# Optimization experiments

Hardware: AMD Instinct MI355X
Metric: run time of the kernel (lower is better)

Reference implementation:

```python
"""Hybrid bidirectional encoder block (1 layer) with sandwich RMSNorm.

h   = x + RMSNorm_post_mix( W_out( sigmoid(g_A) * W_oA(A(xn)) + sigmoid(g_B) * W_oB(B(xn)) ) ),  xn = RMSNorm_pre_mix(x)
out = h + RMSNorm_post_mlp( W2( relu(RMSNorm_pre_mlp(h) W1)^2 ) )

A: LongNet-style dilated sliding-window attention, 3 head groups with (window, dilation)
   = (128,1), (512,4), (2048,16), centred windows, keys gathered by stride, partial rotary
   (first quarter of head dims, theta 500000); group outputs combined per position with
   weights proportional to their softmax denominators.
B: DeepSeek-V3 multi-head latent attention (low-rank q and kv latents, decoupled rotary key),
   dense bidirectional, swept in 128-query blocks.
One combined input projection (A q/k/v, B q-latent / kv-latent / rotary key, both gates).

Inputs: x (BATCH, SEQ, D_MODEL) float32 plus weights.  Output: (BATCH, SEQ, D_MODEL).
"""
import jax, jax.numpy as jnp
from jax import lax

D_MODEL = 1024
BATCH = 2
SEQ = 8192
DEPTH = 1

EPS = 1e-6
A_HEAD_DIM = 64
A_HEADS_PER_GROUP = 4
A_GROUPS = ((128, 1), (512, 4), (2048, 16))
A_HEADS = A_HEADS_PER_GROUP * len(A_GROUPS)
A_WIDTH = A_HEADS * A_HEAD_DIM
A_OUT = A_HEADS_PER_GROUP * A_HEAD_DIM
A_ROT_DIM = A_HEAD_DIM // 4
A_ROPE_THETA = 500000.0
B_HEADS = 8
B_NOPE = 64
B_ROPE = 32
B_QK = B_NOPE + B_ROPE
B_V = 64
B_Q_RANK = 512
B_KV_RANK = 256
B_ROPE_THETA = 10000.0
B_BLOCK = 128
B_OUT = B_HEADS * B_V
D_FF = 4 * D_MODEL
IN_A = 3 * A_WIDTH
IN_B = B_Q_RANK + B_KV_RANK + B_ROPE
IN_G = 2 * D_MODEL
IN_TOTAL = IN_A + IN_B + IN_G


def rms_norm(x, g):
    xf = x.astype(jnp.float32)
    y = xf * lax.rsqrt(jnp.mean(xf * xf, axis=-1, keepdims=True) + EPS)
    return (y * g.astype(jnp.float32)).astype(x.dtype)


def rotary(x, pos, theta, rot_dim):
    half = rot_dim // 2
    inv = jnp.float32(theta) ** (-(jnp.arange(half, dtype=jnp.float32) * 2.0 / rot_dim))
    ang = pos.astype(jnp.float32)[:, None] * inv[None, :]
    cos = jnp.cos(ang)[:, None, :]
    sin = jnp.sin(ang)[:, None, :]
    xr = x[..., :rot_dim].astype(jnp.float32)
    x1, x2 = xr[..., :half], xr[..., half:]
    rot = jnp.concatenate([x1 * cos - x2 * sin, x2 * cos + x1 * sin], axis=-1).astype(x.dtype)
    return jnp.concatenate([rot, x[..., rot_dim:]], axis=-1)


def banded_attention(q, k, v, radius):
    """Centred window attention |i-j| <= radius on independent sequences.
    q,k,v: (N, L, H, D). Returns output (N, L, H, D) and log-denominator (N, L, H)."""
    N, L, H, D = q.shape
    C = radius
    nb = -(-L // C)
    Lp = nb * C
    qb = jnp.pad(q, ((0, 0), (0, Lp - L), (0, 0), (0, 0))).reshape(N, nb, C, H, D)
    pad_kv = ((0, 0), (C, Lp - L + C), (0, 0), (0, 0))
    kp = jnp.pad(k, pad_kv).reshape(N, nb + 2, C, H, D)
    vp = jnp.pad(v, pad_kv).reshape(N, nb + 2, C, H, D)
    kb = jnp.concatenate([kp[:, :-2], kp[:, 1:-1], kp[:, 2:]], axis=2)
    vb = jnp.concatenate([vp[:, :-2], vp[:, 1:-1], vp[:, 2:]], axis=2)
    q_idx = jnp.arange(nb)[:, None] * C + jnp.arange(C)[None, :]
    k_idx = jnp.arange(nb)[:, None] * C - C + jnp.arange(3 * C)[None, :]
    dist = q_idx[:, :, None] - k_idx[:, None, :]
    valid = (jnp.abs(dist) <= radius) & (k_idx[:, None, :] >= 0) & (k_idx[:, None, :] < L)
    s = jnp.einsum('nbqhd,nbkhd->nbhqk', qb, kb).astype(jnp.float32) * (D ** -0.5)
    s = jnp.where(valid[None, :, None], s, -jnp.inf)
    m = jnp.max(s, axis=-1, keepdims=True)
    p = jnp.exp(s - m)
    l = jnp.sum(p, axis=-1, keepdims=True)
    o = jnp.einsum('nbhqk,nbkhd->nbqhd', (p / l).astype(v.dtype), vb)
    lse = (m + jnp.log(l))[..., 0]
    o = o.reshape(N, Lp, H, D)[:, :L]
    lse = lse.transpose(0, 1, 3, 2).reshape(N, Lp, H)[:, :L]
    return o, lse


def dilated_group(q, k, v, window, dilation):
    """Each query attends to offsets 0, +-d, +-2d, ... up to +-window/2 (keys gathered by stride).
    q,k,v: (B, S, H, D)."""
    B, S, H, D = q.shape
    L = S // dilation
    radius = window // (2 * dilation)

    def to_sub(t):
        return t.reshape(B, L, dilation, H, D).transpose(0, 2, 1, 3, 4).reshape(B * dilation, L, H, D)

    o, lse = banded_attention(to_sub(q), to_sub(k), to_sub(v), radius)
    o = o.reshape(B, dilation, L, H, D).transpose(0, 2, 1, 3, 4).reshape(B, S, H, D)
    lse = lse.reshape(B, dilation, L, H).transpose(0, 2, 1, 3).reshape(B, S, H)
    return o, lse


def mixer_dilated(qkv, pos):
    B, S, _ = qkv.shape
    q, k, v = jnp.split(qkv, 3, axis=-1)
    q = rotary(q.reshape(B, S, A_HEADS, A_HEAD_DIM), pos, A_ROPE_THETA, A_ROT_DIM)
    k = rotary(k.reshape(B, S, A_HEADS, A_HEAD_DIM), pos, A_ROPE_THETA, A_ROT_DIM)
    v = v.reshape(B, S, A_HEADS, A_HEAD_DIM)
    outs, lses = [], []
    for g, (window, dilation) in enumerate(A_GROUPS):
        hs = slice(g * A_HEADS_PER_GROUP, (g + 1) * A_HEADS_PER_GROUP)
        o, lse = dilated_group(q[:, :, hs], k[:, :, hs], v[:, :, hs], window, dilation)
        outs.append(o)
        lses.append(lse)
    o = jnp.stack(outs, axis=0)
    w = jax.nn.softmax(jnp.stack(lses, axis=0), axis=0)
    o = jnp.sum(w[..., None].astype(o.dtype) * o, axis=0)
    return o.reshape(B, S, A_OUT)


def mixer_mla(q_c, kv_c, k_pe, pos, q_norm, w_uq, kv_norm, w_ukv):
    B, S, _ = q_c.shape
    q = (rms_norm(q_c, q_norm) @ w_uq).reshape(B, S, B_HEADS, B_QK)
    q = jnp.concatenate([q[..., :B_NOPE], rotary(q[..., B_NOPE:], pos, B_ROPE_THETA, B_ROPE)], axis=-1)
    kv = (rms_norm(kv_c, kv_norm) @ w_ukv).reshape(B, S, B_HEADS, B_NOPE + B_V)
    k_nope, v = kv[..., :B_NOPE], kv[..., B_NOPE:]
    k_pe = rotary(k_pe[:, :, None, :], pos, B_ROPE_THETA, B_ROPE)
    k = jnp.concatenate([k_nope, jnp.broadcast_to(k_pe, (B, S, B_HEADS, B_ROPE))], axis=-1)
    k = k.transpose(0, 2, 1, 3)
    v = v.transpose(0, 2, 1, 3)
    nb = S // B_BLOCK
    q_blocks = q.transpose(0, 2, 1, 3).reshape(B, B_HEADS, nb, B_BLOCK, B_QK).transpose(2, 0, 1, 3, 4)
    scale = B_QK ** -0.5

    def block(qb):
        s = jnp.einsum('bhqd,bhkd->bhqk', qb, k).astype(jnp.float32) * scale
        p = jax.nn.softmax(s, axis=-1)
        return jnp.einsum('bhqk,bhkd->bhqd', p.astype(v.dtype), v)

    o = lax.map(block, q_blocks)
    return o.transpose(1, 0, 3, 2, 4).reshape(B, S, B_OUT)


def setup_inputs(seed: int = 0) -> dict:
    key = jax.random.key(seed)
    ks = jax.random.split(key, 18)
    f = jnp.float32

    def w(k, shape):
        return jax.random.normal(k, shape, f) * (shape[0] ** -0.5)

    def gain(k, n):
        return 1.0 + 0.05 * jax.random.normal(k, (n,), f)

    return {
        "x": jax.random.normal(ks[0], (BATCH, SEQ, D_MODEL), f),
        "norm_mix_pre": gain(ks[1], D_MODEL),
        "w_in": w(ks[2], (D_MODEL, IN_TOTAL)),
        "b_gate": 0.02 * jax.random.normal(ks[3], (IN_G,), f),
        "mla_q_norm": gain(ks[4], B_Q_RANK),
        "mla_w_uq": w(ks[5], (B_Q_RANK, B_HEADS * B_QK)),
        "mla_kv_norm": gain(ks[6], B_KV_RANK),
        "mla_w_ukv": w(ks[7], (B_KV_RANK, B_HEADS * (B_NOPE + B_V))),
        "w_o_a": w(ks[8], (A_OUT, D_MODEL)),
        "w_o_b": w(ks[9], (B_OUT, D_MODEL)),
        "w_out": w(ks[10], (D_MODEL, D_MODEL)),
        "norm_mix_post": gain(ks[11], D_MODEL),
        "norm_mlp_pre": gain(ks[12], D_MODEL),
        "w_ff1": w(ks[13], (D_MODEL, D_FF)),
        "w_ff2": w(ks[14], (D_FF, D_MODEL)),
        "norm_mlp_post": gain(ks[15], D_MODEL),
    }


def reference(x, norm_mix_pre, w_in, b_gate, mla_q_norm, mla_w_uq, mla_kv_norm, mla_w_ukv,
              w_o_a, w_o_b, w_out, norm_mix_post, norm_mlp_pre, w_ff1, w_ff2, norm_mlp_post):
    B, S, D = x.shape
    pos = jnp.arange(S, dtype=jnp.int32)
    h = x
    for _ in range(DEPTH):
        xn = rms_norm(h, norm_mix_pre)
        proj = xn @ w_in
        qkv_a = proj[..., :IN_A]
        q_c = proj[..., IN_A:IN_A + B_Q_RANK]
        kv_c = proj[..., IN_A + B_Q_RANK:IN_A + B_Q_RANK + B_KV_RANK]
        k_pe = proj[..., IN_A + B_Q_RANK + B_KV_RANK:IN_A + IN_B]
        gates = jax.nn.sigmoid(proj[..., IN_A + IN_B:] + b_gate)
        g_a, g_b = gates[..., :D_MODEL], gates[..., D_MODEL:]
        o_a = mixer_dilated(qkv_a, pos) @ w_o_a
        o_b = mixer_mla(q_c, kv_c, k_pe, pos, mla_q_norm, mla_w_uq, mla_kv_norm, mla_w_ukv) @ w_o_b
        mix = (g_a * o_a + g_b * o_b) @ w_out
        h = h + rms_norm(mix, norm_mix_post)
        hn = rms_norm(h, norm_mlp_pre)
        ff = jnp.square(jax.nn.relu(hn @ w_ff1)) @ w_ff2
        h = h + rms_norm(ff, norm_mlp_post)
    return h
```

## Files before the change

kernel.hip:

```cpp
#include <hip/hip_runtime.h>
#include <hip/hip_bf16.h>
#include <cstdio>
#include <cstdint>
#include <cmath>

#ifndef MK_N_LAUNCHES
#define MK_N_LAUNCHES 1
#endif

#define LAS __attribute__((address_space(3)))
#define GAS __attribute__((address_space(1)))
typedef unsigned short bf16_t;
typedef short bf16x8 __attribute__((ext_vector_type(8)));
typedef short s16x4 __attribute__((ext_vector_type(4)));
typedef float f32x4 __attribute__((ext_vector_type(4)));
typedef float f32x16 __attribute__((ext_vector_type(16)));
typedef unsigned u32x4 __attribute__((ext_vector_type(4)));
typedef unsigned u32x2 __attribute__((ext_vector_type(2)));
typedef float f32x2_t __attribute__((ext_vector_type(2)));
typedef __bf16 bf16x2_t __attribute__((ext_vector_type(2)));

constexpr int SEQ = 8192, NB = 2, M = NB * SEQ, DM = 1024, FF = 4096;
constexpr int IN_TOTAL = 5152;
constexpr int NPROJ = 5376;
// ... 196 lines not shown
#define PG8_MMA(ai, bj, At, Bt) do { __builtin_amdgcn_s_setprio(1); _Pragma("unroll") for (int m = 0; m < 4; ++m) _Pragma("unroll") for (int n = 0; n < 2; ++n) _Pragma("unroll") for (int k = 0; k < 2; ++k) \
        acc[ai][bj][m][n] = __builtin_amdgcn_mfma_f32_16x16x32_bf16(Bt[n][k], At[m][k], acc[ai][bj][m][n], 0, 0, 0); __builtin_amdgcn_s_setprio(0); } while (0)
#define PG8_WAIT_V(n) asm volatile("s_waitcnt vmcnt(" #n ")" ::: "memory")
#define PG8_WAIT_L(n) asm volatile("s_waitcnt lgkmcnt(" #n ")" ::: "memory")
#define PG8_BAR __builtin_amdgcn_s_barrier()
#define PG8_SCHED __builtin_amdgcn_sched_barrier(0)
    Unit cur, nxt; int ui = 0;
    if (!S.next(0, cur)) return;
    f32x4 acc[2][2][4][2];
#pragma unroll
    for (int a = 0; a < 2; ++a)
#pragma unroll
        for (int b = 0; b < 2; ++b)
#pragma unroll
            for (int m = 0; m < 4; ++m)
#pragma unroll
                for (int n = 0; n < 2; ++n) acc[a][b][m][n] = (f32x4){0.f, 0.f, 0.f, 0.f};
    bf16x8 At[4][2], B0[2][2], B1[2][2];
    const char* cA = (const char*)g.A + (size_t)cur.pm * tstepA; const char* cB = (const char*)g.Bt + (size_t)cur.pn * tstepB;
    PG8_STAGE(PG8_SB(0, 0), cB, voffB); PG8_STAGE(PG8_SB(0, 1), cB + hstepB, voffB); PG8_STAGE(PG8_SA(0, 0), cA, voffA); PG8_STAGE(PG8_SA(0, 1), cA + hstepA, voffA);
    if (wr == 1) PG8_BAR;
    PG8_WAIT_V(2); PG8_BAR;
    PG8_STAGE(PG8_SB(1, 0), cB + kstep, voffB); PG8_STAGE(PG8_SA(1, 0), cA + kstep, voffA); PG8_STAGE(PG8_SB(1, 1), cB + hstepB + kstep, voffB);
    PG8_WAIT_V(6); PG8_BAR;
    for (;;) {
        const bool has_next = S.next(ui + 1, nxt);
        const char* nA = has_next ? (const char*)g.A + (size_t)nxt.pm * tstepA : cA; const char* nB = has_next ? (const char*)g.Bt + (size_t)nxt.pn * tstepB : cB;
        for (int t = 0; t < nt; t += 2) {
            const bool last = (t == nt - 2);
            const char* a1 = cA + (size_t)(t + 1) * kstep;
            const char* a2 = last ? nA : cA + (size_t)(t + 2) * kstep; const char* b2 = last ? nB : cB + (size_t)(t + 2) * kstep;
            const char* a3 = a2 + kstep; const char* b3 = b2 + kstep;
            PG8_LDB(B0, 0, 0); PG8_LDB(B1, 0, 1); PG8_SCHED; PG8_LDA(At, 0, 0); PG8_STAGE(PG8_SA(1, 1), a1 + hstepA, voffA);
            PG8_WAIT_V(8); PG8_WAIT_L(0); PG8_BAR; PG8_MMA(0, 0, At, B0); PG8_MMA(0, 1, At, B1); PG8_BAR; PG8_SCHED;
            PG8_LDA(At, 0, 1); PG8_STAGE(PG8_SB(0, 0), b2, voffB); PG8_STAGE(PG8_SB(0, 1), b2 + hstepB, voffB); PG8_STAGE(PG8_SA(0, 0), a2, voffA);
            PG8_WAIT_V(8); PG8_WAIT_L(0); PG8_BAR; PG8_MMA(1, 0, At, B0); PG8_MMA(1, 1, At, B1); PG8_BAR; PG8_SCHED;
            PG8_LDB(B0, 1, 0); PG8_LDB(B1, 1, 1); PG8_SCHED; PG8_LDA(At, 1, 0); PG8_STAGE(PG8_SA(0, 1), a2 + hstepA, voffA);
            PG8_WAIT_V(8); PG8_WAIT_L(0); PG8_BAR; PG8_MMA(0, 0, At, B0); PG8_MMA(0, 1, At, B1); PG8_BAR; PG8_SCHED;
            PG8_LDA(At, 1, 1); PG8_STAGE(PG8_SB(1, 0), b3, voffB); PG8_STAGE(PG8_SB(1, 1), b3 + hstepB, voffB); PG8_STAGE(PG8_SA(1, 0), a3, voffA);
            PG8_WAIT_V(8); PG8_WAIT_L(0); PG8_BAR; PG8_MMA(1, 0, At, B0); PG8_MMA(1, 1, At, B1); PG8_BAR; PG8_SCHED;
        }
        if (wr == 0) PG8_BAR;
        E(acc, cur, wr, wc, fr, fq);
        if (!has_next) break;
#pragma unroll
        for (int a = 0; a < 2; ++a)
#pragma unroll
            for (int b = 0; b < 2; ++b)
#pragma unroll
                for (int m = 0; m < 4; ++m)
#pragma unroll
                    for (int n = 0; n < 2; ++n) acc[a][b][m][n] = (f32x4){0.f, 0.f, 0.f, 0.f};
        cur = nxt; cA = nA; cB = nB; ++ui;
        if (wr == 1) PG8_BAR;
    }
    PG8_WAIT_V(0);
    PG8_BAR;
#undef PG8_SA
#undef PG8_SB
#undef PG8_STAGE
#undef PG8_LDA
#undef PG8_LDB
#undef PG8_MMA
#undef PG8_WAIT_V
#undef PG8_WAIT_L
#undef PG8_BAR
#undef PG8_SCHED
}
}

namespace att {
typedef LAS const char* lds_cptr;
typedef short v4i16_t __attribute__((ext_vector_type(4)));
__device__ __forceinline__ int crow(int r, int hi) { return (r & 3) + 8 * (r >> 2) + 4 * hi; }
__device__ __forceinline__ void glds16(const void* gsrc, unsigned lds_dst) { unsigned keep;
    asm volatile("s_mov_b32 %0, m0\n\ts_mov_b32 m0, %2\n\ts_nop 0\n\tglobal_load_lds_dwordx4 %1, off\n\ts_mov_b32 m0, %0" : "=&s"(keep) : "v"(gsrc), "s"(lds_dst) : "memory"); }
__device__ __forceinline__ unsigned cvtpk(float lo, float hi) { return pg8::cvt_pk_bf16(lo, hi); }
__device__ __forceinline__ s16x4 vtr(lds_cptr p) { return __builtin_bit_cast(s16x4, __builtin_amdgcn_ds_read_tr16_b64_v4i16((LAS v4i16_t*)p)); }
__device__ __forceinline__ float halfmax(float m) { auto rr = __builtin_amdgcn_permlane32_swap(__float_as_uint(m), __float_as_uint(m), false, false); return fmaxf(__uint_as_float(rr[0]), __uint_as_float(rr[1])); }
__device__ __forceinline__ float halfsum(float m) { auto rr = __builtin_amdgcn_permlane32_swap(__float_as_uint(m), __float_as_uint(m), false, false); return __uint_as_float(rr[0]) + __uint_as_float(rr[1]); }
#define WAIT_BAR(N) asm volatile("s_waitcnt vmcnt(" #N ") lgkmcnt(0)\n\ts_barrier" ::: "memory")
#define VFRAG(lo, hi) (bf16x8){lo[0], lo[1], lo[2], lo[3], hi[0], hi[1], hi[2], hi[3]}

constexpr int NSLOT = 3, KSLOT = 12288, VSLOT = 8192;
constexpr int LDS_K = 0, LDS_V = NSLOT * KSLOT, LDS_OST = LDS_V + NSLOT * VSLOT, OST_W = 32 * 144, LDS_END = LDS_OST + 8 * OST_W;
static_assert(LDS_END <= 131072, "attention LDS");
constexpr float THRL = 8.f;

__device__ __forceinline__ void mla_unit(int b, int h, int qb, const bf16_t* MQ, const bf16_t* MKV, const bf16_t* KPE, bf16_t* MIX, LAS unsigned char* shm) {
    const int tid = threadIdx.x, lane = tid & 63, r32 = lane & 31, hi = lane >> 5; const int wid = __builtin_amdgcn_readfirstlane(tid >> 6);
    const long rowbase = (long)b * SEQ; const int q0 = qb * 256;
    const bf16_t* Qw = MQ + (rowbase + q0 + wid * 32) * LD_MQ + h * 96;
    const unsigned lds0 = (unsigned)(uintptr_t)shm;
    const bf16_t* ksrc0 = MKV + (rowbase + lane) * LD_MKV + h * 128 + wid * 8;
    const bf16_t* ksrc1 = KPE + (rowbase + lane) * LD_KPE + (wid & 3) * 8;
    const bf16_t* vsrc = MKV + (rowbase + 16 * (wid & 3) + (lane >> 2)) * LD_MKV + h * 128 + 64 + (wid >> 2) * 32 + (lane & 3) * 8;
    const unsigned kdst0 = lds0 + LDS_K + wid * 1024, kdst1 = lds0 + LDS_K + (8 + (wid & 3)) * 1024, vdst = lds0 + LDS_V + wid * 1024;
#define DMA_T(t, s) do { glds16(ksrc0 + (long)(t) * 64 * LD_MKV, (unsigned)__builtin_amdgcn_readfirstlane(kdst0 + (s) * KSLOT)); \
                         glds16(ksrc1 + (long)(t) * 64 * LD_KPE, (unsigned)__builtin_amdgcn_readfirstlane(kdst1 + (s) * KSLOT)); \
                         glds16(vsrc + (long)(t) * 64 * LD_MKV, (unsigned)__builtin_amdgcn_readfirstlane(vdst + (s) * VSLOT)); } while (0)
    const lds_cptr shm3 = (lds_cptr)shm;
    const lds_cptr kp0 = shm3 + LDS_K + hi * 1024 + r32 * 16;
    const lds_cptr vp0 = shm3 + LDS_V + ((lane >> 4) & 1) * 32 + (lane & 3) * 8 + (4 * hi + ((lane & 15) >> 2)) * 64;
    constexpr int NT = SEQ / 64;
    DMA_T(0, 0); DMA_T(1, 1);
    bf16x8 qr[6];
#pragma unroll
    for (int d0 = 0; d0 < 6; ++d0) qr[d0] = *(const bf16x8*)(Qw + (long)r32 * LD_MQ + d0 * 16 + hi * 8);
    float mhat = 0.f, l_reg = 0.f; f32x16 o[2]; o[0] = f32x16{}; o[1] = f32x16{}; f32x16 negm = f32x16{};
    int sl = 0;
#pragma unroll 1
    for (int t = 0; t < NT; ++t) {
        if (t + 1 < NT) WAIT_BAR(3); else WAIT_BAR(0);
        { int s2 = sl + 2; if (s2 >= 3) s2 -= 3; if (t + 2 < NT) DMA_T(t + 2, s2); }
        f32x16 C0 = negm, C1 = negm;
        const lds_cptr kp = kp0 + sl * KSLOT;
#pragma unroll
        for (int d0 = 0; d0 < 6; ++d0) {
            const bf16x8 k0 = *(const LAS bf16x8*)(kp + d0 * 2048), k1 = *(const LAS bf16x8*)(kp + d0 * 2048 + 512);
            C0 = __builtin_amdgcn_mfma_f32_32x32x16_bf16(k0, qr[d0], C0, 0, 0, 0);
            C1 = __builtin_amdgcn_mfma_f32_32x32x16_bf16(k1, qr[d0], C1, 0, 0, 0);
        }
        float rm = fmaxf(C0[0], C1[0]);
#pragma unroll
        for (int r = 1; r < 16; ++r) rm = fmaxf(rm, fmaxf(C0[r], C1[r]));
        rm = halfmax(rm);
        if (t == 0 || __any(rm > THRL)) {
            const float dl = (t == 0) ? rm : fmaxf(rm, 0.f);
            mhat += dl;
#pragma unroll
            for (int r = 0; r < 16; ++r) { C0[r] -= dl; C1[r] -= dl; negm[r] = -mhat; }
            if (t > 0) { const float f = __builtin_amdgcn_exp2f(-dl); l_reg *= f;
#pragma unroll
                for (int r = 0; r < 16; ++r) { o[0][r] *= f; o[1][r] *= f; } }
        }
        float sacc = 0.f;
#pragma unroll
        for (int r = 0; r < 16; ++r) { C0[r] = __builtin_amdgcn_exp2f(C0[r]); C1[r] = __builtin_amdgcn_exp2f(C1[r]); sacc += C0[r] + C1[r]; }
        l_reg += sacc;
        u32x4 pw[4];
#pragma unroll
        for (int k = 0; k < 4; ++k) { pw[0][k] = cvtpk(C0[2 * k], C0[2 * k + 1]); pw[1][k] = cvtpk(C0[8 + 2 * k], C0[9 + 2 * k]); pw[2][k] = cvtpk(C1[2 * k], C1[2 * k + 1]); pw[3][k] = cvtpk(C1[8 + 2 * k], C1[9 + 2 * k]); }
        const lds_cptr vp = vp0 + sl * VSLOT;
#pragma unroll
        for (int d0 = 0; d0 < 2; ++d0)
#pragma unroll
            for (int ks = 0; ks < 4; ++ks) {
                const s16x4 lo = vtr(vp + d0 * 4096 + ks * 1024), hh = vtr(vp + d0 * 4096 + ks * 1024 + 512);
                o[d0] = __builtin_amdgcn_mfma_f32_32x32x16_bf16(VFRAG(lo, hh), __builtin_bit_cast(bf16x8, pw[ks]), o[d0], 0, 0, 0);
            }
        sl = (sl == 2) ? 0 : sl + 1;
    }
    l_reg = halfsum(l_reg);
    const float inv = 1.0f / l_reg;
    LAS unsigned char* stg = shm + LDS_OST + wid * OST_W;
#pragma unroll
    for (int d0 = 0; d0 < 2; ++d0)
#pragma unroll
        for (int rq = 0; rq < 4; ++rq) {
            u32x2 w; w.x = cvtpk(o[d0][4 * rq] * inv, o[d0][4 * rq + 1] * inv); w.y = cvtpk(o[d0][4 * rq + 2] * inv, o[d0][4 * rq + 3] * inv);
            *(LAS u32x2*)(stg + r32 * 144 + (32 * d0 + 8 * rq + 4 * hi) * 2) = w;
        }
    asm volatile("s_waitcnt lgkmcnt(0)" ::: "memory");
    bf16_t* Ow = MIX + (rowbase + q0 + wid * 32) * LD_MIX + 256 + h * 64;
#pragma unroll
    for (int i = 0; i < 4; ++i) { const int id = i * 64 + lane, row = id >> 3, ch = id & 7; const u32x4 v = *(const LAS u32x4*)(stg + row * 144 + ch * 16); *(u32x4*)(Ow + (long)row * LD_MIX + ch * 8) = v; }
    asm volatile("s_waitcnt lgkmcnt(0)\n\ts_barrier" ::: "memory");
#undef DMA_T
}

__device__ __forceinline__ void dil_task(int b, int hg, int c5, int r, const bf16_t* QKVA, bf16_t* MIX, LAS unsigned char* vl) {
    const int lane = threadIdx.x & 63, r32 = lane & 31, hi = lane >> 5;
    const long rowb = (long)b * SEQ;
    const int tq = 512 * c5 + r + 16 * r32;
    float m = -1e30f, l = 0.f; f32x16 o[2]; o[0] = f32x16{}; o[1] = f32x16{};
    const lds_cptr vp = (lds_cptr)vl + ((lane >> 4) & 1) * 32 + (lane & 3) * 8 + (4 * hi + ((lane & 15) >> 2)) * 64;
#pragma unroll 1
    for (int g = 0; g < 3; ++g) {
        const int sh = 2 * g, d = 1 << sh, sq = 16 >> sh, L = SEQ >> sh, nblk = (g == 0) ? 20 : (g == 1 ? 8 : 5), head = 4 * g + hg;
        const int rho = r & (d - 1), lq0 = (512 * c5 + r - rho) >> sh, lk0 = lq0 - 64, lq = lq0 + sq * r32;
        const bf16_t* Kb = QKVA + 768 + head * 64 + hi * 8;
        const bf16_t* Vb = QKVA + 1536 + head * 64;
        bf16x8 qf[4];
#pragma unroll
        for (int d0 = 0; d0 < 4; ++d0) qf[d0] = *(const bf16x8*)(QKVA + (rowb + tq) * LD_QKVA + head * 64 + d0 * 16 + hi * 8);
        bf16x8 kf[4]; u32x4 vv[4];
#define DIL_LOAD(kb) do { int lk = lk0 + 32 * (kb) + r32; lk = lk < 0 ? 0 : (lk > L - 1 ? L - 1 : lk); const bf16_t* kr = Kb + (rowb + (long)lk * d + rho) * LD_QKVA; \
            _Pragma("unroll") for (int d0 = 0; d0 < 4; ++d0) kf[d0] = *(const bf16x8*)(kr + d0 * 16); \
            _Pragma("unroll") for (int ii = 0; ii < 4; ++ii) { const int id = ii * 64 + lane, key = id >> 3, c8 = id & 7; int lv = lk0 + 32 * (kb) + key; lv = lv < 0 ? 0 : (lv > L - 1 ? L - 1 : lv); \
                vv[ii] = *(const u32x4*)(Vb + (rowb + (long)lv * d + rho) * LD_QKVA + c8 * 8); } } while (0)
        DIL_LOAD(0);
#pragma unroll 1
        for (int kb = 0; kb < nblk; ++kb) {
#pragma unroll
            for (int ii = 0; ii < 4; ++ii) { const int id = ii * 64 + lane, key = id >> 3, c8 = id & 7; *(LAS u32x4*)(vl + ((c8 >> 2) * 2 + (key >> 4)) * 1024 + (key & 15) * 64 + (c8 & 3) * 16) = vv[ii]; }
            f32x16 C = f32x16{};
#pragma unroll
            for (int d0 = 0; d0 < 4; ++d0) C = __builtin_amdgcn_mfma_f32_32x32x16_bf16(kf[d0], qf[d0], C, 0, 0, 0);
            if (kb + 1 < nblk) DIL_LOAD(kb + 1);
            const int kbase = lk0 + 32 * kb;
            float rm = -INFINITY;
#pragma unroll
            for (int rr = 0; rr < 16; ++rr) { const int lk = kbase + crow(rr, hi); const int df = lq - lk; const bool ok = (lk >= 0) && (lk < L) && (df <= 64) && (df >= -64); C[rr] = ok ? C[rr] : -INFINITY; rm = fmaxf(rm, C[rr]); }
            rm = halfmax(rm);
            const float mn = fmaxf(m, rm), f = __builtin_amdgcn_exp2f(m - mn); m = mn; l *= f;
#pragma unroll
            for (int rr = 0; rr < 16; ++rr) { o[0][rr] *= f; o[1][rr] *= f; }
            float sacc = 0.f;
#pragma unroll
            for (int rr = 0; rr < 16; ++rr) { C[rr] = __builtin_amdgcn_exp2f(C[rr] - mn); sacc += C[rr]; }
            l += sacc;
            u32x4 pw[2];
#pragma unroll
            for (int k = 0; k < 4; ++k) { pw[0][k] = cvtpk(C[2 * k], C[2 * k + 1]); pw[1][k] = cvtpk(C[8 + 2 * k], C[9 + 2 * k]); }
#pragma unroll
            for (int d0 = 0; d0 < 2; ++d0)
#pragma unroll
                for (int ks = 0; ks < 2; ++ks) {
                    const s16x4 lo = vtr(vp + d0 * 2048 + ks * 1024), hh = vtr(vp + d0 * 2048 + ks * 1024 + 512);
                    o[d0] = __builtin_amdgcn_mfma_f32_32x32x16_bf16(VFRAG(lo, hh), __builtin_bit_cast(bf16x8, pw[ks]), o[d0], 0, 0, 0);
                }
        }
#undef DIL_LOAD
    }
    l = halfsum(l);
    const float inv = 1.0f / l;
    bf16_t* Ow = MIX + (rowb + tq) * LD_MIX + hg * 64;
#pragma unroll
    for (int d0 = 0; d0 < 2; ++d0)
#pragma unroll
        for (int rq = 0; rq < 4; ++rq) {
            u32x2 w; w.x = cvtpk(o[d0][4 * rq] * inv, o[d0][4 * rq + 1] * inv); w.y = cvtpk(o[d0][4 * rq + 2] * inv, o[d0][4 * rq + 3] * inv);
            *(u32x2*)(Ow + 32 * d0 + 8 * rq + 4 * hi) = w;
        }
}
#undef WAIT_BAR
#undef VFRAG
}

constexpr int NWAVES = 8;
constexpr int RING_OFF = 0, RING_BYTES = 131072;
constexpr int LDSCTL_OFF = RING_BYTES, MISC_OFF = LDSCTL_OFF + 320;
constexpr int LDS_BYTES = 147456;
constexpr int CW_BAR = 4096;
constexpr int N_PHASES = 10;
constexpr int N_LAUNCHES = MK_N_LAUNCHES;

#define XB_TMO      128
#define XB_XCNT(j)  (256  + 64 * (j))
#define XB_XSUB(j)  (1280 + 64 * (j))
#define XB_XGEN(j)  (2304 + 64 * (j))
// ... 27 lines not shown
    nloc = mine > 0u ? mine : 1u; nx = cnt > 0u ? cnt : 1u;
}
__device__ __forceinline__ void xcd_barrier(const XcdBarrier& b) {
    asm volatile("s_waitcnt vmcnt(0)" ::: "memory");
    __syncthreads();
    if (threadIdx.x == 0) {
        unsigned* bar = b.bar;
        __builtin_amdgcn_s_waitcnt(0);
        unsigned nloc = b.st[0], nx = b.st[1];
        if (nloc == 0u) { xcd_barrier_complete(bar, b.x, nloc, nx); b.st[0] = nloc; b.st[1] = nx; }
        const unsigned old = xb_add(&bar[XB_XSUB(b.x)], 1u);
        const unsigned gen = old / nloc;
        if (old + 1u == (gen + 1u) * nloc) {
            __builtin_amdgcn_fence(__ATOMIC_RELEASE, "agent");
            asm volatile("s_waitcnt vmcnt(0)" ::: "memory");
            const unsigned og = xb_add(&bar[XB_TOP], 1u);
            const unsigned tg = og / nx;
            if (og + 1u == (tg + 1u) * nx) xb_add(&bar[XB_TOPGEN], 1u);
            else XB_SPIN(xb_ld(&bar[XB_TOPGEN]) == tg, bar);
            __builtin_amdgcn_fence(__ATOMIC_ACQUIRE, "agent");
            xb_add(&bar[XB_XGEN(b.x)], 1u);
            asm volatile("s_waitcnt vmcnt(0)" ::: "memory");
        } else {
            XB_SPIN(xb_ld(&bar[XB_XGEN(b.x)]) == gen, bar);
            __builtin_amdgcn_fence(__ATOMIC_ACQUIRE, "agent");
            asm volatile("s_waitcnt vmcnt(0)" ::: "memory");
        }
    }
    __syncthreads();
}

__device__ __forceinline__ unsigned f2bf(float f) { unsigned u = __builtin_bit_cast(unsigned, f); return (u + 0x7fffu + ((u >> 16) & 1u)) >> 16; }
__device__ __forceinline__ unsigned pk2(float lo, float hi) { return f2bf(lo) | (f2bf(hi) << 16); }
__device__ __forceinline__ float wave_sum(float v) {
#pragma unroll
    for (int o = 1; o < 64; o <<= 1) v += __shfl_xor(v, o);
    return v;
}
__device__ __forceinline__ void transpose_item(const float* W, int N, bf16_t* WT, int ldk, int koff, int drow0, const float* kgain, LAS float* scr, int k0, int n0, int lane) {
#pragma unroll 8
    for (int i = 0; i < 32; ++i) { const int kk = 2 * i + (lane >> 5); float w = W[(size_t)(k0 + kk) * N + n0 + (lane & 31)]; if (kgain) w *= kgain[k0 + kk]; scr[kk * 33 + (lane & 31)] = w; }
    asm volatile("s_waitcnt lgkmcnt(0)" ::: "memory");
    const int c = lane & 7;
#pragma unroll
    for (int j = 0; j < 4; ++j) { const int n = (lane >> 3) + 8 * j; const LAS float* s = scr + (8 * c) * 33 + n;
        u32x4 o; o.x = pk2(s[0 * 33], s[1 * 33]); o.y = pk2(s[2 * 33], s[3 * 33]); o.z = pk2(s[4 * 33], s[5 * 33]); o.w = pk2(s[6 * 33], s[7 * 33]);
        *(u32x4*)(WT + (size_t)(drow0 + n) * ldk + koff + k0 + 8 * c) = o; }
    asm volatile("s_waitcnt lgkmcnt(0)" ::: "memory");
}

struct Args {
    const float* in[16]; float* out; unsigned char* ws;
    float invA[8]; float invB[16];
    int ph_lo, ph_hi;
};

__global__ void __launch_bounds__(NWAVES * 64, 2) mega_fwd(Args args) {
    extern __shared__ __attribute__((aligned(16))) unsigned char lds_raw[];
    LAS unsigned char* lds = (LAS unsigned char*)lds_raw;
    volatile LAS unsigned* MISC = (volatile LAS unsigned*)(lds + MISC_OFF);
    const int tid = threadIdx.x, lane = tid & 63, wave = __builtin_amdgcn_readfirstlane(tid >> 6);
    const int G = gridDim.x; const int bx = blockIdx.x;
    const int vcu = (G % 8 == 0) ? (bx % 8) * (G / 8) + bx / 8 : bx;
    unsigned char* ws = args.ws;
    const float* x = args.in[0];
    float* out = args.out;
    bf16_t* Win_t = (bf16_t*)(ws + WS_WIN); bf16_t* Wuq_t = (bf16_t*)(ws + WS_WUQ); bf16_t* Wukv_t = (bf16_t*)(ws + WS_WUKV); bf16_t* Wo_t = (bf16_t*)(ws + WS_WO);
    bf16_t* Wout_t = (bf16_t*)(ws + WS_WOUT); bf16_t* Wf1_t = (bf16_t*)(ws + WS_WF1); bf16_t* Wf2_t = (bf16_t*)(ws + WS_WF2);
    float* CSA = (float*)(ws + WS_CSA); float* CSB = (float*)(ws + WS_CSB); float* SSQ = (float*)(ws + WS_SSQ);
    bf16_t* XN = (bf16_t*)(ws + WS_XN); bf16_t* MKV = XN; bf16_t* HN = (bf16_t*)(ws + WS_HN);
    bf16_t* QKVA = (bf16_t*)(ws + WS_QKVA); bf16_t* QC = (bf16_t*)(ws + WS_QC); bf16_t* KVC = (bf16_t*)(ws + WS_KVC); bf16_t* KPE = (bf16_t*)(ws + WS_KPE);
    bf16_t* MQ = (bf16_t*)(ws + WS_MQ); bf16_t* MIX = (bf16_t*)(ws + WS_MIX); bf16_t* U = (bf16_t*)(ws + WS_U); bf16_t* HID = (bf16_t*)(ws + WS_HID);
    float* MIXF = (float*)(ws + WS_F32); float* FFO = (float*)(ws + WS_FFO);
    bf16_t* GATES = (bf16_t*)out;

    for (int u = tid; u < (LDS_BYTES - LDSCTL_OFF) / 4; u += NWAVES * 64) ((LAS unsigned*)(lds + LDSCTL_OFF))[u] = 0u;
    __syncthreads();
    XcdBarrier bar; bar.bar = (unsigned*)(ws + WS_CTL) + CW_BAR; bar.x = 0; bar.st = nullptr;
    if (N_LAUNCHES == 1) bar = xcd_barrier_post((unsigned*)(ws + WS_CTL) + CW_BAR, MISC + 8);
    const int lo = args.ph_lo, hi_ph = args.ph_hi;
#ifndef PH_MASK
#define PH_MASK 0x3ff
#endif
#define IN(k) (((PH_MASK >> (k)) & 1) && lo <= (k) && (k) < hi_ph)
#define SEAM(k) do { if (IN(k) && IN((k) + 1)) xcd_barrier(bar); } while (0)
    const int gw = vcu * NWAVES + wave, NGW = G * NWAVES;

    if (IN(0)) {
        LAS float* scr = (LAS float*)(lds + RING_OFF + wave * 16384);
        constexpr int I_IN = (1024 / 64) * (IN_TOTAL / 32), I_UQ = (512 / 64) * (768 / 32), I_UKV = (256 / 64) * (1024 / 32), I_OA = (256 / 64) * (1024 / 32), I_OB = (512 / 64) * (1024 / 32),
                      I_OUT = (1024 / 64) * (1024 / 32), I_F1 = (1024 / 64) * (4096 / 32), I_F2 = (4096 / 64) * (1024 / 32);
        constexpr int NITEMS = I_IN + I_UQ + I_UKV + I_OA + I_OB + I_OUT + I_F1 + I_F2;
        for (int it = gw; it < NITEMS; it += NGW) {
            int r = it;
            if (r < I_IN) { const int nblk = IN_TOTAL / 32, kb = r / nblk, nb = r % nblk, n0 = 32 * nb;
                int dshift = 0; if (n0 >= 3072 && n0 < 3104) dshift = 5120 - 3072; else if (n0 >= 3104) dshift = -32;
                transpose_item(args.in[2], IN_TOTAL, Win_t, 1024, 0, n0 + dshift, nullptr, scr, 64 * kb, n0, lane); continue; } r -= I_IN;
            if (r < I_UQ) { const int nblk = 768 / 32; transpose_item(args.in[5], 768, Wuq_t, 512, 0, 32 * (r % nblk), args.in[4], scr, 64 * (r / nblk), 32 * (r % nblk), lane); continue; } r -= I_UQ;
            if (r < I_UKV) { const int nblk = 1024 / 32; transpose_item(args.in[7], 1024, Wukv_t, 256, 0, 32 * (r % nblk), args.in[6], scr, 64 * (r / nblk), 32 * (r % nblk), lane); continue; } r -= I_UKV;
            if (r < I_OA) { const int nblk = 1024 / 32; transpose_item(args.in[8], 1024, Wo_t, 768, 0, 32 * (r % nblk), nullptr, scr, 64 * (r / nblk), 32 * (r % nblk), lane); continue; } r -= I_OA;
            if (r < I_OB) { const int nblk = 1024 / 32; transpose_item(args.in[9], 1024, Wo_t, 768, 256, 32 * (r % nblk), nullptr, scr, 64 * (r / nblk), 32 * (r % nblk), lane); continue; } r -= I_OB;
            if (r < I_OUT) { const int nblk = 1024 / 32; transpose_item(args.in[10], 1024, Wout_t, 1024, 0, 32 * (r % nblk), nullptr, scr, 64 * (r / nblk), 32 * (r % nblk), lane); continue; } r -= I_OUT;
            if (r < I_F1) { const int nblk = 4096 / 32; transpose_item(args.in[13], 4096, Wf1_t, 1024, 0, 32 * (r % nblk), nullptr, scr, 64 * (r / nblk), 32 * (r % nblk), lane); continue; } r -= I_F1;
            { const int nblk = 1024 / 32; transpose_item(args.in[14], 1024, Wf2_t, 4096, 0, 32 * (r % nblk), nullptr, scr, 64 * (r / nblk), 32 * (r % nblk), lane); }
        }
        for (int i = gw * 64 + lane; i < (NPROJ - IN_TOTAL) * 1024 / 8; i += NGW * 64) ((u32x4*)(Win_t + (size_t)IN_TOTAL * 1024))[i] = (u32x4){0u, 0u, 0u, 0u};
        for (int i = gw * 64 + lane; i < SEQ * 24; i += NGW * 64) {
            const int pos = i / 24, j = i % 24; const float inv = (j < 8) ? args.invA[j] : args.invB[j - 8];
            const float ang = (float)pos * inv; double rev = (double)ang * 0.15915494309189535; rev -= __builtin_floor(rev); const float fr = (float)rev;
            const float c = __builtin_amdgcn_cosf(fr), s = __builtin_amdgcn_sinf(fr);
            if (j < 8) { CSA[pos * 16 + j] = c; CSA[pos * 16 + 8 + j] = s; } else { CSB[pos * 32 + (j - 8)] = c; CSB[pos * 32 + 16 + (j - 8)] = s; }
        }
        const float* gpre = args.in[1];
        for (int m = gw; m < M; m += NGW) {
            const f32x4* xr = (const f32x4*)(x + (size_t)m * DM) + lane; f32x4 v[4]; float s = 0.f;
#pragma unroll
            for (int j = 0; j < 4; ++j) { v[j] = xr[64 * j]; s += (v[j].x * v[j].x + v[j].y * v[j].y) + (v[j].z * v[j].z + v[j].w * v[j].w); }
            const float rstd = __builtin_amdgcn_rsqf(wave_sum(s) * (1.f / DM) + EPS);
            unsigned long long* o8 = (unsigned long long*)(XN + (size_t)m * DM) + lane;
#pragma unroll
            for (int j = 0; j < 4; ++j) { const f32x4 gg = ((const f32x4*)gpre)[lane + 64 * j];
                o8[64 * j] = (unsigned long long)pk2(v[j].x * rstd * gg.x, v[j].y * rstd * gg.y) | ((unsigned long long)pk2(v[j].z * rstd * gg.z, v[j].w * rstd * gg.w) << 32); }
        }
    }
    SEAM(0);
    if (IN(1)) {
        pg8::Gemm g{XN, Win_t, 1024, 1024, 1024}; pg8::StaticOrder S; S.init(M, NPROJ, G, bx);
        pg8::Epi<0> E; E.a = pg8::EpiArgs{QKVA, QC, KVC, GATES, KPE, nullptr, SSQ, args.in[3], CSA, CSB, nullptr};
        pg8::gemm_phase(lds + RING_OFF, g, S, E);
    }
    SEAM(1);
    if (IN(2)) {
        { pg8::Gemm g{QC, Wuq_t, LD_QC, 512, 512}; pg8::StaticOrder S; S.init(M, 768, G, bx);
          pg8::Epi<1> E; E.a = pg8::EpiArgs{MQ, nullptr, nullptr, nullptr, nullptr, nullptr, SSQ, nullptr, CSA, CSB, nullptr};
          pg8::gemm_phase(lds + RING_OFF, g, S, E); }
        { pg8::Gemm g{KVC, Wukv_t, LD_KVC, 256, 256}; pg8::StaticOrder S; S.init(M, 1024, G, bx);
          pg8::Epi<2> E; E.a = pg8::EpiArgs{MKV, nullptr, nullptr, nullptr, nullptr, nullptr, SSQ, nullptr, CSA, CSB, nullptr};
          pg8::gemm_phase(lds + RING_OFF, g, S, E); }
    }
    SEAM(2);
    if (IN(3)) {
        {
            for (int task = gw; task < 2048; task += NGW) {
                const int cu = task >> 3, w = task & 7;
                att::dil_task(cu >> 7, (cu >> 1) & 3, (cu >> 3) & 15, ((cu & 1) << 3) | w, QKVA, MIX, lds + RING_OFF + wave * 4096);
            }
        }
        asm volatile("s_waitcnt vmcnt(0) lgkmcnt(0)" ::: "memory");
        __syncthreads();
        for (int uix = vcu; uix < 512; uix += G) {
            att::mla_unit((uix >> 5) >> 3, (uix >> 5) & 7, uix & 31, MQ, MKV, KPE, MIX, lds + RING_OFF);
        }
    }
    SEAM(3);
    if (IN(4)) {
        { pg8::Gemm g{MIX, Wo_t, LD_MIX, 768, 256}; pg8::StaticOrder S; S.init(M, 1024, G, bx);
          pg8::Epi<3> E; E.a = pg8::EpiArgs{U, nullptr, nullptr, nullptr, nullptr, nullptr, nullptr, nullptr, nullptr, nullptr, GATES};
          pg8::gemm_phase(lds + RING_OFF, g, S, E); }
        asm volatile("s_waitcnt vmcnt(0)" ::: "memory"); __syncthreads();
        { pg8::Gemm g{MIX + 256, Wo_t + 256, LD_MIX, 768, 512}; pg8::StaticOrder S; S.init(M, 1024, G, bx);
          pg8::Epi<4> E; E.a = pg8::EpiArgs{U, nullptr, nullptr, nullptr, nullptr, nullptr, nullptr, nullptr, nullptr, nullptr, GATES};
          pg8::gemm_phase(lds + RING_OFF, g, S, E); }
    }
    SEAM(4);
    if (IN(5)) {
        pg8::Gemm g{U, Wout_t, 1024, 1024, 1024}; pg8::StaticOrder S; S.init(M, 1024, G, bx);
        pg8::Epi<5> E; E.a = pg8::EpiArgs{nullptr, nullptr, nullptr, nullptr, nullptr, MIXF, SSQ, nullptr, nullptr, nullptr, nullptr};
        pg8::gemm_phase(lds + RING_OFF, g, S, E);
    }
    SEAM(5);
    if (IN(6)) {
        const float* gpost = args.in[11]; const float* gmlp = args.in[12];
        for (int m = gw; m < M; m += NGW) {
            float ss = 0.f; { const f32x4* sp = (const f32x4*)(SSQ + (size_t)m * 16);
#pragma unroll
                for (int j = 0; j < 4; ++j) { const f32x4 t = sp[j]; ss += (t.x + t.y) + (t.z + t.w); } }
            const float r1 = __builtin_amdgcn_rsqf(ss * (1.f / DM) + EPS);
            const f32x4* xr = (const f32x4*)(x + (size_t)m * DM) + lane; const f32x4* mr = (const f32x4*)(MIXF + (size_t)m * DM) + lane; f32x4* hr = (f32x4*)(out + (size_t)m * DM) + lane;
            f32x4 hv[4]; float s = 0.f;
#pragma unroll
            for (int j = 0; j < 4; ++j) { const f32x4 gg = ((const f32x4*)gpost)[lane + 64 * j]; hv[j] = xr[64 * j] + mr[64 * j] * r1 * gg; hr[64 * j] = hv[j]; s += (hv[j].x * hv[j].x + hv[j].y * hv[j].y) + (hv[j].z * hv[j].z + hv[j].w * hv[j].w); }
            const float r2 = __builtin_amdgcn_rsqf(wave_sum(s) * (1.f / DM) + EPS);
            unsigned long long* o8 = (unsigned long long*)(HN + (size_t)m * DM) + lane;
#pragma unroll
            for (int j = 0; j < 4; ++j) { const f32x4 gg = ((const f32x4*)gmlp)[lane + 64 * j];
                o8[64 * j] = (unsigned long long)pk2(hv[j].x * r2 * gg.x, hv[j].y * r2 * gg.y) | ((unsigned long long)pk2(hv[j].z * r2 * gg.z, hv[j].w * r2 * gg.w) << 32); }
        }
    }
    SEAM(6);
    if (IN(7)) {
        pg8::Gemm g{HN, Wf1_t, 1024, 1024, 1024}; pg8::StaticOrder S; S.init(M, FF, G, bx);
        pg8::Epi<6> E; E.a = pg8::EpiArgs{HID, nullptr, nullptr, nullptr, nullptr, nullptr, nullptr, nullptr, nullptr, nullptr, nullptr};
        pg8::gemm_phase(lds + RING_OFF, g, S, E);
    }
    SEAM(7);
    if (IN(8)) {
        pg8::Gemm g{HID, Wf2_t, FF, FF, FF}; pg8::StaticOrder S; S.init(M, 1024, G, bx);
        pg8::Epi<5> E; E.a = pg8::EpiArgs{nullptr, nullptr, nullptr, nullptr, nullptr, FFO, SSQ, nullptr, nullptr, nullptr, nullptr};
        pg8::gemm_phase(lds + RING_OFF, g, S, E);
    }
    SEAM(8);
    if (IN(9)) {
        const float* gp = args.in[15];
        for (int m = gw; m < M; m += NGW) {
            float ss = 0.f; { const f32x4* sp = (const f32x4*)(SSQ + (size_t)m * 16);
#pragma unroll
                for (int j = 0; j < 4; ++j) { const f32x4 t = sp[j]; ss += (t.x + t.y) + (t.z + t.w); } }
            const float r1 = __builtin_amdgcn_rsqf(ss * (1.f / DM) + EPS);
            const f32x4* fr = (const f32x4*)(FFO + (size_t)m * DM) + lane; f32x4* hr = (f32x4*)(out + (size_t)m * DM) + lane;
#pragma unroll
            for (int j = 0; j < 4; ++j) { const f32x4 gg = ((const f32x4*)gp)[lane + 64 * j]; hr[64 * j] = hr[64 * j] + fr[64 * j] * r1 * gg; }
        }
    }
#undef IN
#undef SEAM
}

extern "C" void kernel_launch(void* const* d_in, const int* in_sizes, int n_in, void* d_out, int out_size, void* d_ws, size_t ws_size, hipStream_t stream) {
    static int grid = 0;
    if (grid == 0) {
        if (n_in != 16 || in_sizes[0] != M * DM || out_size != M * DM || ws_size < 256 * MiB) { fprintf(stderr, "kernel_launch: unexpected shapes (n_in %d, ws %zu)\n", n_in, ws_size); grid = -1; return; }
        int dev = 0, cus = 0, per_cu = 0;
        if (hipGetDevice(&dev) != hipSuccess || hipDeviceGetAttribute(&cus, hipDeviceAttributeMultiprocessorCount, dev) != hipSuccess) { grid = -1; return; }
        if (hipFuncSetAttribute((const void*)mega_fwd, hipFuncAttributeMaxDynamicSharedMemorySize, LDS_BYTES) != hipSuccess) { fprintf(stderr, "kernel_launch: hipFuncSetAttribute failed\n"); grid = -1; return; }
        if (hipOccupancyMaxActiveBlocksPerMultiprocessor(&per_cu, (const void*)mega_fwd, NWAVES * 64, LDS_BYTES) != hipSuccess || per_cu < 1) fprintf(stderr, "kernel_launch: occupancy query says %d\n", per_cu);
        (void)hipGetLastError();
        grid = cus;
    }
    if (grid < 0) return;
    (void)hipMemsetAsync((char*)d_ws + WS_CTL, 0, CTL_ZERO_BYTES, stream);
    Args a{};
    for (int i = 0; i < 16; ++i) a.in[i] = (const float*)d_in[i];
    a.out = (float*)d_out; a.ws = (unsigned char*)d_ws;
// ... 6 lines not shown
```

Measured before the change: 1.225 ms.

## Software-pipeline MLA attention loop with 4-slot ring and deferred exp

Restructures the MLA attention inner loop so the QK MFMAs for tile t+1 are interleaved with the bf16 packing/summing of tile t's probabilities, and the PV MFMAs are interleaved with the exp2 of the next tile, using sched barriers. The DMA ring goes from 3 to 4 slots to prefetch one tile further ahead. The per-tile max-rescale check is replaced by a rare-path check on the row sum exceeding a large threshold, which recomputes the tile with a new running max. It also adds REP_* macros for repeating phases (default 1). This raises register pressure and LDS use, and the lazy rescale relies on sums staying under the threshold.

Measured after the change: 1.129 ms. -7.8%, faster.

```diff
diff --git a/kernel.hip b/kernel.hip
--- a/kernel.hip
+++ b/kernel.hip
@@ -302,10 +302,10 @@
 #define WAIT_BAR(N) asm volatile("s_waitcnt vmcnt(" #N ") lgkmcnt(0)\n\ts_barrier" ::: "memory")
 #define VFRAG(lo, hi) (bf16x8){lo[0], lo[1], lo[2], lo[3], hi[0], hi[1], hi[2], hi[3]}
 
-constexpr int NSLOT = 3, KSLOT = 12288, VSLOT = 8192;
+constexpr int NSLOT = 4, KSLOT = 12288, VSLOT = 8192;
 constexpr int LDS_K = 0, LDS_V = NSLOT * KSLOT, LDS_OST = LDS_V + NSLOT * VSLOT, OST_W = 32 * 144, LDS_END = LDS_OST + 8 * OST_W;
 static_assert(LDS_END <= 131072, "attention LDS");
-constexpr float THRL = 8.f;
+constexpr float PBIG = 4096.f;
 
 __device__ __forceinline__ void mla_unit(int b, int h, int qb, const bf16_t* MQ, const bf16_t* MKV, const bf16_t* KPE, bf16_t* MIX, LAS unsigned char* shm) {
     const int tid = threadIdx.x, lane = tid & 63, r32 = lane & 31, hi = lane >> 5; const int wid = __builtin_amdgcn_readfirstlane(tid >> 6);
@@ -323,54 +323,91 @@
     const lds_cptr kp0 = shm3 + LDS_K + hi * 1024 + r32 * 16;
     const lds_cptr vp0 = shm3 + LDS_V + ((lane >> 4) & 1) * 32 + (lane & 3) * 8 + (4 * hi + ((lane & 15) >> 2)) * 64;
     constexpr int NT = SEQ / 64;
-    DMA_T(0, 0); DMA_T(1, 1);
+    DMA_T(0, 0); DMA_T(1, 1); DMA_T(2, 2);
     bf16x8 qr[6];
 #pragma unroll
     for (int d0 = 0; d0 < 6; ++d0) qr[d0] = *(const bf16x8*)(Qw + (long)r32 * LD_MQ + d0 * 16 + hi * 8);
+    asm volatile("s_waitcnt vmcnt(0)" ::: "memory");
+#pragma unroll
+    for (int d0 = 0; d0 < 6; ++d0) asm volatile("" : "+v"(qr[d0]));
+    __builtin_amdgcn_s_barrier();
     float mhat = 0.f, l_reg = 0.f; f32x16 o[2]; o[0] = f32x16{}; o[1] = f32x16{}; f32x16 negm = f32x16{};
-    int sl = 0;
+    bf16x8 kf[12]; u32x4 pw[4]; s16x4 vlo[8], vhi[8];
+#define SB() __builtin_amdgcn_sched_barrier(0)
+#define MF(D, A, B, C) D = __builtin_amdgcn_mfma_f32_32x32x16_bf16(A, B, C, 0, 0, 0)
+#define MLA_KF(off) do { const lds_cptr kp_ = kp0 + (off); _Pragma("unroll") for (int d0 = 0; d0 < 6; ++d0) { kf[2 * d0] = *(const LAS bf16x8*)(kp_ + d0 * 2048); kf[2 * d0 + 1] = *(const LAS bf16x8*)(kp_ + d0 * 2048 + 512); } } while (0)
+#define GA(P0, P1, j) do { sa0 += P0[2 * (j)]; sa1 += P0[2 * (j) + 1]; sa2 += P1[2 * (j)]; sa3 += P1[2 * (j) + 1]; \
+        pw[(j) >> 2][(j) & 3] = cvtpk(P0[2 * (j)], P0[2 * (j) + 1]); pw[2 + ((j) >> 2)][(j) & 3] = cvtpk(P1[2 * (j)], P1[2 * (j) + 1]); } while (0)
+#define EX4(X, B) do { X[B] = __builtin_amdgcn_exp2f(X[B]); X[B + 1] = __builtin_amdgcn_exp2f(X[B + 1]); X[B + 2] = __builtin_amdgcn_exp2f(X[B + 2]); X[B + 3] = __builtin_amdgcn_exp2f(X[B + 3]); } while (0)
+#define PAF(k) __builtin_bit_cast(bf16x8, pw[k])
+#define QK12(N0, N1, CI) do { MF(N0, kf[0], qr[0], CI); MF(N1, kf[1], qr[0], CI); _Pragma("unroll") for (int d0 = 1; d0 < 6; ++d0) { MF(N0, kf[2 * d0], qr[d0], N0); MF(N1, kf[2 * d0 + 1], qr[d0], N1); } } while (0)
+#define RARE(P0, P1, N0, N1, tt, HASN) do { MLA_KF(((tt) & 3) * KSLOT); f32x16 R0, R1; QK12(R0, R1, negm); \
+        float rm_ = fmaxf(R0[0], R1[0]); _Pragma("unroll") for (int r = 1; r < 16; ++r) rm_ = fmaxf(rm_, fmaxf(R0[r], R1[r])); rm_ = halfmax(rm_); \
+        const float dl_ = fmaxf(rm_, 0.f), f_ = __builtin_amdgcn_exp2f(-dl_); mhat += dl_; l_reg *= f_; \
+        _Pragma("unroll") for (int r = 0; r < 16; ++r) { o[0][r] *= f_; o[1][r] *= f_; negm[r] = -mhat; P0[r] = __builtin_amdgcn_exp2f(R0[r] - dl_); P1[r] = __builtin_amdgcn_exp2f(R1[r] - dl_); if (HASN) { N0[r] -= dl_; N1[r] -= dl_; } } \
+        sa0 = 0.f; sa1 = 0.f; sa2 = 0.f; sa3 = 0.f; _Pragma("unroll") for (int j = 0; j < 8; ++j) GA(P0, P1, j); sacc = (sa0 + sa1) + (sa2 + sa3); } while (0)
+#define VREADS(tt) do { const lds_cptr vp_ = vp0 + ((tt) & 3) * VSLOT; _Pragma("unroll") for (int i = 0; i < 8; ++i) { vlo[i] = vtr(vp_ + (i >> 2) * 4096 + (i & 3) * 1024); vhi[i] = vtr(vp_ + (i >> 2) * 4096 + (i & 3) * 1024 + 512); } } while (0)
+#define VF(i) VFRAG(vlo[i], vhi[i])
+#define STEP(P0, P1, N0, N1, tt) do { \
+        WAIT_BAR(3); \
+        if ((tt) + 3 < NT) DMA_T((tt) + 3, ((tt) + 3) & 3); \
+        MLA_KF((((tt) + 1) & 3) * KSLOT); \
+        float sa0 = 0.f, sa1 = 0.f, sa2 = 0.f, sa3 = 0.f, sacc; SB(); \
+        MF(N0, kf[0], qr[0], negm); GA(P0, P1, 0); SB(); \
+        MF(N1, kf[1], qr[0], negm); GA(P0, P1, 1); SB(); \
+        MF(N0, kf[2], qr[1], N0);   GA(P0, P1, 2); SB(); \
+        MF(N1, kf[3], qr[1], N1);   GA(P0, P1, 3); SB(); \
+        MF(N0, kf[4], qr[2], N0);   GA(P0, P1, 4); SB(); \
+        MF(N1, kf[5], qr[2], N1);   GA(P0, P1, 5); SB(); \
+        MF(N0, kf[6], qr[3], N0);   GA(P0, P1, 6); SB(); \
+        MF(N1, kf[7], qr[3], N1);   GA(P0, P1, 7); SB(); \
+        MF(N0, kf[8], qr[4], N0); MF(N1, kf[9], qr[4], N1); MF(N0, kf[10], qr[5], N0); MF(N1, kf[11], qr[5], N1); \
+        sacc = (sa0 + sa1) + (sa2 + sa3); SB(); \
+        if (__builtin_expect(__any(sacc > PBIG), 0)) { RARE(P0, P1, N0, N1, tt, true); } \
+        l_reg += sacc; \
+        VREADS(tt); SB(); \
+        MF(o[0], VF(0), PAF(0), o[0]); EX4(N0, 0);  SB(); \
+        MF(o[1], VF(4), PAF(0), o[1]); EX4(N0, 4);  SB(); \
+        MF(o[0], VF(1), PAF(1), o[0]); EX4(N0, 8);  SB(); \
+        MF(o[1], VF(5), PAF(1), o[1]); EX4(N0, 12); SB(); \
+        MF(o[0], VF(2), PAF(2), o[0]); EX4(N1, 0);  SB(); \
+        MF(o[1], VF(6), PAF(2), o[1]); EX4(N1, 4);  SB(); \
+        MF(o[0], VF(3), PAF(3), o[0]); EX4(N1, 8);  SB(); \
+        MF(o[1], VF(7), PAF(3), o[1]); EX4(N1, 12); SB(); \
+    } while (0)
+    f32x16 pA0, pA1, pB0, pB1;
+    { MLA_KF(0); QK12(pA0, pA1, negm);
+      float rm = fmaxf(pA0[0], pA1[0]);
+#pragma unroll
+      for (int r = 1; r < 16; ++r) rm = fmaxf(rm, fmaxf(pA0[r], pA1[r]));
+      rm = halfmax(rm); mhat = rm;
+#pragma unroll
+      for (int r = 0; r < 16; ++r) { negm[r] = -mhat; pA0[r] = __builtin_amdgcn_exp2f(pA0[r] - rm); pA1[r] = __builtin_amdgcn_exp2f(pA1[r] - rm); } }
+    int t = 0;
 #pragma unroll 1
-    for (int t = 0; t < NT; ++t) {
-        if (t + 1 < NT) WAIT_BAR(3); else WAIT_BAR(0);
-        { int s2 = sl + 2; if (s2 >= 3) s2 -= 3; if (t + 2 < NT) DMA_T(t + 2, s2); }
-        f32x16 C0 = negm, C1 = negm;
-        const lds_cptr kp = kp0 + sl * KSLOT;
-#pragma unroll
-        for (int d0 = 0; d0 < 6; ++d0) {
-            const bf16x8 k0 = *(const LAS bf16x8*)(kp + d0 * 2048), k1 = *(const LAS bf16x8*)(kp + d0 * 2048 + 512);
-            C0 = __builtin_amdgcn_mfma_f32_32x32x16_bf16(k0, qr[d0], C0, 0, 0, 0);
-            C1 = __builtin_amdgcn_mfma_f32_32x32x16_bf16(k1, qr[d0], C1, 0, 0, 0);
-        }
-        float rm = fmaxf(C0[0], C1[0]);
-#pragma unroll
-        for (int r = 1; r < 16; ++r) rm = fmaxf(rm, fmaxf(C0[r], C1[r]));
-        rm = halfmax(rm);
-        if (t == 0 || __any(rm > THRL)) {
-            const float dl = (t == 0) ? rm : fmaxf(rm, 0.f);
-            mhat += dl;
-#pragma unroll
-            for (int r = 0; r < 16; ++r) { C0[r] -= dl; C1[r] -= dl; negm[r] = -mhat; }
-            if (t > 0) { const float f = __builtin_amdgcn_exp2f(-dl); l_reg *= f;
-#pragma unroll
-                for (int r = 0; r < 16; ++r) { o[0][r] *= f; o[1][r] *= f; } }
-        }
-        float sacc = 0.f;
-#pragma unroll
-        for (int r = 0; r < 16; ++r) { C0[r] = __builtin_amdgcn_exp2f(C0[r]); C1[r] = __builtin_amdgcn_exp2f(C1[r]); sacc += C0[r] + C1[r]; }
-        l_reg += sacc;
-        u32x4 pw[4];
-#pragma unroll
-        for (int k = 0; k < 4; ++k) { pw[0][k] = cvtpk(C0[2 * k], C0[2 * k + 1]); pw[1][k] = cvtpk(C0[8 + 2 * k], C0[9 + 2 * k]); pw[2][k] = cvtpk(C1[2 * k], C1[2 * k + 1]); pw[3][k] = cvtpk(C1[8 + 2 * k], C1[9 + 2 * k]); }
-        const lds_cptr vp = vp0 + sl * VSLOT;
-#pragma unroll
-        for (int d0 = 0; d0 < 2; ++d0)
-#pragma unroll
-            for (int ks = 0; ks < 4; ++ks) {
-                const s16x4 lo = vtr(vp + d0 * 4096 + ks * 1024), hh = vtr(vp + d0 * 4096 + ks * 1024 + 512);
-                o[d0] = __builtin_amdgcn_mfma_f32_32x32x16_bf16(VFRAG(lo, hh), __builtin_bit_cast(bf16x8, pw[ks]), o[d0], 0, 0, 0);
-            }
-        sl = (sl == 2) ? 0 : sl + 1;
-    }
+    for (; t < NT - 2; t += 2) { STEP(pA0, pA1, pB0, pB1, t); STEP(pB0, pB1, pA0, pA1, t + 1); }
+    { WAIT_BAR(0);
+      MLA_KF(((NT - 1) & 3) * KSLOT);
+      float sa0 = 0.f, sa1 = 0.f, sa2 = 0.f, sa3 = 0.f, sacc;
+      QK12(pB0, pB1, negm);
+#pragma unroll
+      for (int j = 0; j < 8; ++j) GA(pA0, pA1, j);
+      sacc = (sa0 + sa1) + (sa2 + sa3);
+      if (__builtin_expect(__any(sacc > PBIG), 0)) { RARE(pA0, pA1, pB0, pB1, NT - 2, true); }
+      l_reg += sacc;
+      VREADS(NT - 2);
+#pragma unroll
+      for (int ks = 0; ks < 4; ++ks) { MF(o[0], VF(ks), PAF(ks), o[0]); MF(o[1], VF(4 + ks), PAF(ks), o[1]); }
+      EX4(pB0, 0); EX4(pB0, 4); EX4(pB0, 8); EX4(pB0, 12); EX4(pB1, 0); EX4(pB1, 4); EX4(pB1, 8); EX4(pB1, 12); }
+    { float sa0 = 0.f, sa1 = 0.f, sa2 = 0.f, sa3 = 0.f, sacc;
+#pragma unroll
+      for (int j = 0; j < 8; ++j) GA(pB0, pB1, j);
+      sacc = (sa0 + sa1) + (sa2 + sa3);
+      if (__builtin_expect(__any(sacc > PBIG), 0)) { RARE(pB0, pB1, pA0, pA1, NT - 1, false); }
+      l_reg += sacc;
+      VREADS(NT - 1);
+#pragma unroll
+      for (int ks = 0; ks < 4; ++ks) { MF(o[0], VF(ks), PAF(ks), o[0]); MF(o[1], VF(4 + ks), PAF(ks), o[1]); } }
     l_reg = halfsum(l_reg);
     const float inv = 1.0f / l_reg;
     LAS unsigned char* stg = shm + LDS_OST + wid * OST_W;
@@ -387,6 +424,17 @@
     for (int i = 0; i < 4; ++i) { const int id = i * 64 + lane, row = id >> 3, ch = id & 7; const u32x4 v = *(const LAS u32x4*)(stg + row * 144 + ch * 16); *(u32x4*)(Ow + (long)row * LD_MIX + ch * 8) = v; }
     asm volatile("s_waitcnt lgkmcnt(0)\n\ts_barrier" ::: "memory");
 #undef DMA_T
+#undef SB
+#undef MF
+#undef MLA_KF
+#undef GA
+#undef EX4
+#undef PAF
+#undef QK12
+#undef RARE
+#undef VREADS
+#undef VF
+#undef STEP
 }
 
 __device__ __forceinline__ void dil_task(int b, int hg, int c5, int r, const bf16_t* QKVA, bf16_t* MIX, LAS unsigned char* vl) {
@@ -580,6 +628,18 @@
 #ifndef PH_MASK
 #define PH_MASK 0x3ff
 #endif
+#ifndef REP_DIL
+#define REP_DIL 1
+#endif
+#ifndef REP_MLA
+#define REP_MLA 1
+#endif
+#ifndef REP_P0
+#define REP_P0 1
+#endif
+#ifndef REP_P1
+#define REP_P1 1
+#endif
 #define IN(k) (((PH_MASK >> (k)) & 1) && lo <= (k) && (k) < hi_ph)
 #define SEAM(k) do { if (IN(k) && IN((k) + 1)) xcd_barrier(bar); } while (0)
     const int gw = vcu * NWAVES + wave, NGW = G * NWAVES;
@@ -638,7 +698,7 @@
     }
     SEAM(2);
     if (IN(3)) {
-        {
+        for (int rep = 0; rep < REP_DIL; ++rep) {
             for (int task = gw; task < 2048; task += NGW) {
                 const int cu = task >> 3, w = task & 7;
                 att::dil_task(cu >> 7, (cu >> 1) & 3, (cu >> 3) & 15, ((cu & 1) << 3) | w, QKVA, MIX, lds + RING_OFF + wave * 4096);
@@ -646,7 +706,7 @@
         }
         asm volatile("s_waitcnt vmcnt(0) lgkmcnt(0)" ::: "memory");
         __syncthreads();
-        for (int uix = vcu; uix < 512; uix += G) {
+        for (int rep = 0; rep < REP_MLA; ++rep) for (int uix = vcu; uix < 512; uix += G) {
             att::mla_unit((uix >> 5) >> 3, (uix >> 5) & 7, uix & 31, MQ, MKV, KPE, MIX, lds + RING_OFF);
         }
     }
```
